# Performance work log

Hardware: AMD Instinct MI355X
Metric: run time of the kernel (lower is better)

Reference implementation:

```python
import jax, jax.numpy as jnp
from jax import lax

D_MODEL = 2048
BATCH = 2
SEQ = 8192
DEPTH = 4
DEC_BATCH = 16
DEC_SEQ = 64

CHUNK = 64
N_MIXERS = 2
N_RWKV_LAYERS = (DEPTH + 1) // 2
N_GLA_LAYERS = DEPTH // 2
RWKV_HEAD = 64
RWKV_HEADS = D_MODEL // RWKV_HEAD
RWKV_DECAY_LORA = 96
RWKV_AAA_LORA = 96
RWKV_MV_LORA = 64
RWKV_GATE_LORA = 256
RWKV_GN_EPS = 64e-5
GLA_HEADS = 4
GLA_DK = D_MODEL // 2
GLA_DV = D_MODEL
GLA_HEAD_K = GLA_DK // GLA_HEADS
GLA_HEAD_V = GLA_DV // GLA_HEADS
GLA_GATE_RANK = 16
GLA_GATE_NORMALIZER = 16.0
GLA_NORM_EPS = 1e-5
FFN_HIDDEN = 5632
CONV_WIDTH = 3
NORM_EPS = 1e-6


def rmsnorm(x, g):
    xf = x.astype(jnp.float32)
    y = xf * lax.rsqrt(jnp.mean(xf * xf, axis=-1, keepdims=True) + NORM_EPS)
    return y.astype(x.dtype) * g


def _wkv7_step(S, inp):
    r, d, k, v, kk, a = inp
    sa = jnp.einsum('bhvk,bhk->bhv', S, -kk)
    S = S * d[:, :, None, :] + sa[..., None] * (kk * a)[:, :, None, :] + v[..., None] * k[:, :, None, :]
    o = jnp.einsum('bhvk,bhk->bhv', S, r)
    return S, o


def rwkv7_time_mix(x, x_prev, wkv0, v_first, vres, mix, w0, w1, w2, a0, a1, a2,
                   g1, g2, k_k, k_a, r_k, wr, wk, wv, wo, lnx_w, lnx_b):
    B, T, D = x.shape
    H, N = RWKV_HEADS, RWKV_HEAD
    xx = jnp.concatenate([x_prev[:, None, :].astype(x.dtype), x[:, :-1, :]], axis=1) - x
    xr, xw, xk, xv, xa, xg = [x + xx * mix[m] for m in range(6)]
    r = xr @ wr
    w = -jax.nn.softplus(-(w0 + jnp.tanh(xw @ w1) @ w2)) - 0.5
    k = xk @ wk
    v = xv @ wv
    if vres is None:
        v_first = v
    else:
        v0, v1, v2 = vres
        v = v + (v_first - v) * jax.nn.sigmoid(v0 + (xv @ v1) @ v2)
    a = jax.nn.sigmoid(a0 + (xa @ a1) @ a2)
    g = jax.nn.sigmoid(xg @ g1) @ g2
    kk = (k * k_k).reshape(B, T, H, N).astype(jnp.float32)
    kk = kk / jnp.maximum(jnp.sqrt(jnp.sum(kk * kk, axis=-1, keepdims=True)), 1e-12)
    k = k * (1 + (a - 1) * k_a)
    heads = lambda t: t.reshape(B, T, H, N).astype(jnp.float32)
    rh, kh, vh, ah = heads(r), heads(k), heads(v), heads(a)
    dh = jnp.exp(-jnp.exp(heads(w)))
    tmaj = lambda t: jnp.moveaxis(t, 1, 0)
    S, o = lax.scan(_wkv7_step, wkv0.astype(jnp.float32),
                    (tmaj(rh), tmaj(dh), tmaj(kh), tmaj(vh), tmaj(kk), tmaj(ah)))
    o = jnp.moveaxis(o, 0, 1)
    mu = jnp.mean(o, axis=-1, keepdims=True)
    var = jnp.mean(jnp.square(o - mu), axis=-1, keepdims=True)
    o = ((o - mu) * lax.rsqrt(var + RWKV_GN_EPS)).reshape(B, T, D).astype(x.dtype) * lnx_w + lnx_b
    bonus = (jnp.sum(rh * kh * r_k, axis=-1, keepdims=True) * vh).reshape(B, T, D).astype(x.dtype)
    out = ((o + bonus) * g) @ wo
    return out, x[:, -1, :], S.astype(wkv0.dtype), v_first


def gla_chunked(q, k, v, g, S0):
    B, H, T, DK = q.shape
    C = min(CHUNK, T)
    n = T // C
    blk = lambda t: jnp.moveaxis(t.reshape(B, H, n, C, t.shape[-1]), 2, 0)
    causal = jnp.tril(jnp.ones((C, C), dtype=bool))

    def step(S, inp):
        qc, kc, vc, gc = inp
        cum = jnp.cumsum(gc, axis=-2)
        last = cum[:, :, -1:, :]
        qe = qc * jnp.exp(cum)
        ke = kc * jnp.exp(-cum)
        scores = jnp.where(causal, jnp.einsum('bhid,bhjd->bhij', qe, ke), 0.0)
        o = jnp.einsum('bhij,bhjv->bhiv', scores, vc) + jnp.einsum('bhid,bhdv->bhiv', qe, S)
        S = S * jnp.exp(last)[:, :, 0, :, None] + jnp.einsum('bhjd,bhjv->bhdv', kc * jnp.exp(last - cum), vc)
        return S, o

    S, o = lax.scan(step, S0, (blk(q), blk(k), blk(v), blk(g)))
    o = jnp.moveaxis(o, 0, 2).reshape(B, H, T, v.shape[-1])
    return o, S


def gla_time_mix(x, S0, w_in, gk_w2, gk_b, head_norm, wo):
    B, T, D = x.shape
    proj = x @ w_in
    q, k, v, gate, lr = jnp.split(
        proj, [GLA_DK, 2 * GLA_DK, 2 * GLA_DK + GLA_DV, 2 * GLA_DK + 2 * GLA_DV], axis=-1)
    gk = jax.nn.log_sigmoid((lr @ gk_w2 + gk_b).astype(jnp.float32)) / GLA_GATE_NORMALIZER
    hk = lambda t: t.reshape(B, T, GLA_HEADS, GLA_HEAD_K).transpose(0, 2, 1, 3).astype(jnp.float32)
    qh = hk(q) * GLA_HEAD_K ** -0.5
    kh, gh = hk(k), hk(gk)
    vh = v.reshape(B, T, GLA_HEADS, GLA_HEAD_V).transpose(0, 2, 1, 3).astype(jnp.float32)
    o, S = gla_chunked(qh, kh, vh, gh, S0.astype(jnp.float32))
    o = o * lax.rsqrt(jnp.mean(o * o, axis=-1, keepdims=True) + GLA_NORM_EPS)
    o = o.transpose(0, 2, 1, 3).astype(x.dtype) * head_norm
    o = o.reshape(B, T, GLA_DV) * jax.nn.silu(gate)
    return o @ wo, S.astype(S0.dtype)


def conv_ffn(x, conv_state, w_up, conv_w, conv_b, w_down):
    T = x.shape[1]
    u = x @ w_up
    up = jnp.concatenate([conv_state.astype(u.dtype), u], axis=1)
    c = conv_b + sum(conv_w[i] * up[:, i:i + T] for i in range(CONV_WIDTH))
    val, gate = jnp.split(c, 2, axis=-1)
    return (jax.nn.silu(gate) * val) @ w_down, up[:, T:]


def run_trunk(x, shift_st, wkv_st, gla_st, conv_st, prm):
    new_shift, new_wkv, new_gla, new_conv = [], [], [], []
    v_first = None
    for i in range(DEPTH):
        h = rmsnorm(x, prm['norm_mix'][i])
        j = i // N_MIXERS
        if i % N_MIXERS == 0:
            vres = None if j == 0 else (prm['rwkv_v0'][j - 1], prm['rwkv_v1'][j - 1], prm['rwkv_v2'][j - 1])
            out, s_shift, s_wkv, v_first = rwkv7_time_mix(
                h, shift_st[j], wkv_st[j], v_first, vres, prm['rwkv_mix'][j],
                prm['rwkv_w0'][j], prm['rwkv_w1'][j], prm['rwkv_w2'][j],
                prm['rwkv_a0'][j], prm['rwkv_a1'][j], prm['rwkv_a2'][j],
                prm['rwkv_g1'][j], prm['rwkv_g2'][j], prm['rwkv_k_k'][j], prm['rwkv_k_a'][j],
                prm['rwkv_r_k'][j], prm['rwkv_wr'][j], prm['rwkv_wk'][j], prm['rwkv_wv'][j],
                prm['rwkv_wo'][j], prm['rwkv_lnx_w'][j], prm['rwkv_lnx_b'][j])
            new_shift.append(s_shift)
            new_wkv.append(s_wkv)
        else:
            out, s_gla = gla_time_mix(h, gla_st[j], prm['gla_w_in'][j], prm['gla_gk_w2'][j],
                                      prm['gla_gk_b'][j], prm['gla_head_norm'][j], prm['gla_wo'][j])
            new_gla.append(s_gla)
        x = x + out
        h = rmsnorm(x, prm['norm_ffn'][i])
        out, s_conv = conv_ffn(h, conv_st[i], prm['ffn_w_up'][i], prm['ffn_conv_w'][i],
                               prm['ffn_conv_b'][i], prm['ffn_w_down'][i])
        new_conv.append(s_conv)
        x = x + out
    y = rmsnorm(x, prm['norm_final'])
    return y, jnp.stack(new_shift), jnp.stack(new_wkv), jnp.stack(new_gla), jnp.stack(new_conv)


def setup_inputs(seed: int = 0) -> dict:
    key = jax.random.key(seed)
    ks = jax.random.split(key, 40)
    f32 = jnp.float32
    nrm = lambda k, shape, s: jax.random.normal(k, shape, f32) * s
    LA, LB, D, H, N, F2 = N_RWKV_LAYERS, N_GLA_LAYERS, D_MODEL, RWKV_HEADS, RWKV_HEAD, 2 * FFN_HIDDEN
    w_in_cols = 2 * GLA_DK + 2 * GLA_DV + GLA_GATE_RANK
    conv_shift = jnp.zeros((CONV_WIDTH, F2), f32).at[CONV_WIDTH - 1].set(1.0)
    return {
        'x_prompt': nrm(ks[0], (BATCH, SEQ, D), 1.0),
        'x_sample': nrm(ks[1], (DEC_BATCH, DEC_SEQ, D), 1.0),
        'state_rwkv_shift': nrm(ks[2], (LA, DEC_BATCH, D), 1.0),
        'state_rwkv_wkv': nrm(ks[3], (LA, DEC_BATCH, H, N, N), 0.2),
        'state_gla': nrm(ks[4], (LB, DEC_BATCH, GLA_HEADS, GLA_HEAD_K, GLA_HEAD_V), 0.1),
        'state_ffn_conv': nrm(ks[5], (DEPTH, DEC_BATCH, CONV_WIDTH - 1, F2), 1.0),
        'norm_mix': 1.0 + nrm(ks[6], (DEPTH, D), 0.02),
        'norm_ffn': 1.0 + nrm(ks[7], (DEPTH, D), 0.02),
        'norm_final': 1.0 + nrm(ks[8], (D,), 0.02),
        'rwkv_mix': jax.random.uniform(ks[9], (LA, 6, D), f32),
        'rwkv_w0': jax.random.uniform(ks[10], (LA, D), f32, -6.0, -1.0),
        'rwkv_w1': nrm(ks[11], (LA, D, RWKV_DECAY_LORA), D ** -0.5),
        'rwkv_w2': nrm(ks[12], (LA, RWKV_DECAY_LORA, D), 0.1 * RWKV_DECAY_LORA ** -0.5),
        'rwkv_a0': nrm(ks[13], (LA, D), 0.1),
        'rwkv_a1': nrm(ks[14], (LA, D, RWKV_AAA_LORA), D ** -0.5),
        'rwkv_a2': nrm(ks[15], (LA, RWKV_AAA_LORA, D), 0.1 * RWKV_AAA_LORA ** -0.5),
        'rwkv_v0': nrm(ks[16], (LA - 1, D), 0.1),
        'rwkv_v1': nrm(ks[17], (LA - 1, D, RWKV_MV_LORA), D ** -0.5),
        'rwkv_v2': nrm(ks[18], (LA - 1, RWKV_MV_LORA, D), 0.1 * RWKV_MV_LORA ** -0.5),
        'rwkv_g1': nrm(ks[19], (LA, D, RWKV_GATE_LORA), D ** -0.5),
        'rwkv_g2': nrm(ks[20], (LA, RWKV_GATE_LORA, D), RWKV_GATE_LORA ** -0.5),
        'rwkv_k_k': 0.85 + nrm(ks[21], (LA, D), 0.05),
        'rwkv_k_a': 1.0 + nrm(ks[22], (LA, D), 0.05),
        'rwkv_r_k': nrm(ks[23], (LA, H, N), 0.1),
        'rwkv_wr': nrm(ks[24], (LA, D, D), D ** -0.5),
        'rwkv_wk': nrm(ks[25], (LA, D, D), D ** -0.5),
        'rwkv_wv': nrm(ks[26], (LA, D, D), D ** -0.5),
        'rwkv_wo': nrm(ks[27], (LA, D, D), 0.5 * D ** -0.5),
        'rwkv_lnx_w': 1.0 + nrm(ks[28], (LA, D), 0.02),
        'rwkv_lnx_b': nrm(ks[29], (LA, D), 0.01),
        'gla_w_in': nrm(ks[30], (LB, D, w_in_cols), D ** -0.5),
        'gla_gk_w2': nrm(ks[31], (LB, GLA_GATE_RANK, GLA_DK), GLA_GATE_RANK ** -0.5),
        'gla_gk_b': nrm(ks[32], (LB, GLA_DK), 0.1),
        'gla_head_norm': 1.0 + nrm(ks[33], (LB, GLA_HEAD_V), 0.02),
        'gla_wo': nrm(ks[34], (LB, GLA_DV, D), 0.5 * GLA_DV ** -0.5),
        'ffn_w_up': nrm(ks[35], (DEPTH, D, F2), D ** -0.5),
        'ffn_conv_w': conv_shift + nrm(ks[36], (DEPTH, CONV_WIDTH, F2), 0.3),
        'ffn_conv_b': nrm(ks[37], (DEPTH, F2), 0.01),
        'ffn_w_down': nrm(ks[38], (DEPTH, FFN_HIDDEN, D), 0.5 * FFN_HIDDEN ** -0.5),
    }
# ... rest of the reference not shown
```

## Files before the change

kernel.hip:

```cpp
#include <hip/hip_runtime.h>
#include <hip/hip_cooperative_groups.h>
#include <cstdio>
#include <cstdint>
namespace cg = cooperative_groups;

#define LAS __attribute__((address_space(3)))
typedef unsigned short bf16_t;
typedef short bf16x8 __attribute__((ext_vector_type(8)));
typedef float f32x4 __attribute__((ext_vector_type(4)));
typedef float f32x16 __attribute__((ext_vector_type(16)));
typedef unsigned u32x4 __attribute__((ext_vector_type(4)));
typedef unsigned u32x2 __attribute__((ext_vector_type(2)));

constexpr int DM = 2048, MROWS = 17408, MPROMPT = 16384;
constexpr int FH = 5632, F2 = 11264;
constexpr int LDS_BYTES = 147456;
constexpr size_t MiB = 1u << 20;
constexpr size_t WS_WT = 1 * MiB;
constexpr size_t WS_A = 411 * MiB;
constexpr size_t WS_B = 819 * MiB;
constexpr size_t WS_VF = 1227 * MiB;
constexpr size_t WS_END = 1295 * MiB;
constexpr size_t ACT = (size_t)MROWS * DM;
constexpr size_t RW_SZ = (size_t)7168 * 2048 + (size_t)8192 * 256 + (size_t)2048 * 2048;
// ... 412 lines not shown
#pragma unroll
                        for (int i = 0; i < 8; ++i) { kk[i] = k[i] * k_k[col + i]; ss += kk[i] * kk[i]; }
                        ss = sum8(ss, lane);
                        const float inv = 1.f / fmaxf(sqrtf(ss), 1e-12f);
                        float rk = 0.f;
#pragma unroll
                        for (int i = 0; i < 8; ++i) { kk[i] *= inv; bb[i] = kk[i] * a[i]; km[i] = k[i] * (1.f + (a[i] - 1.f) * k_a[col + i]); rk += r[i] * km[i] * r_k[col + i]; }
                        rk = sum8(rk, lane);
                        if ((tid & 7) == 0) RK[(size_t)(r0 + st) * 32 + h] = rk;
                        *(LAS f32x4*)(LB + st * 64 + c0) = d0; *(LAS f32x4*)(LB + st * 64 + c0 + 4) = d1;
#pragma unroll
                        for (int i = 0; i < 8; i += 2) { const unsigned pk = cvt_pk_bf16(v[i], v[i + 1]); VTs[(c0 + i) * 72 + st] = (bf16_t)(pk & 0xffffu); VTs[(c0 + i + 1) * 72 + st] = (bf16_t)(pk >> 16); }
                    }
                    S1_BAR;
                    {
                        const int cc_ = tid & 63, tq_ = tid >> 6; float pf[8]; float run = 0.f;
#pragma unroll
                        for (int j = 0; j < 8; ++j) { run += LB[(8 * tq_ + j) * 64 + cc_]; pf[j] = run; }
                        AAB[tq_ * 64 + cc_] = run;
                        S1_BAR;
                        float ofs = 0.f;
#pragma unroll
                        for (int g = 0; g < 7; ++g) ofs += (g < tq_) ? AAB[g * 64 + cc_] : 0.f;
#pragma unroll
                        for (int j = 0; j < 8; ++j) LB[(8 * tq_ + j) * 64 + cc_] = pf[j] + ofs;
                    }
                    S1_BAR;
                    {
                        float ah[8], bh[8], kh[8], rh[8];
#pragma unroll
                        for (int i = 0; i < 8; ++i) { const float Lt = LB[st * 64 + c0 + i]; const float e3 = __expf(Lt), e2 = __expf(-Lt), e1 = __expf(Lt - ld[i]);
                            ah[i] = -kk[i] * e1; bh[i] = bb[i] * e2; kh[i] = km[i] * e2; rh[i] = r[i] * e3;
                            if (st == 63) { DTS[c0 + i] = e3; DTg[(size_t)item * 64 + c0 + i] = e3; } }
                        *(LAS u32x4*)(AH + st * 72 + c0) = pack8(ah); *(LAS u32x4*)(RH + st * 72 + c0) = pack8(rh);
                        *(LAS u32x4*)(BH + st * 72 + c0) = pack8(bh); *(LAS u32x4*)(KH + st * 72 + c0) = pack8(kh);
#pragma unroll
                        for (int i = 0; i < 8; i += 2) { const unsigned p1 = cvt_pk_bf16(bh[i], bh[i + 1]), p2 = cvt_pk_bf16(kh[i], kh[i + 1]);
                            BHT[(c0 + i) * 72 + st] = (bf16_t)(p1 & 0xffffu); BHT[(c0 + i + 1) * 72 + st] = (bf16_t)(p1 >> 16);
                            KHT[(c0 + i) * 72 + st] = (bf16_t)(p2 & 0xffffu); KHT[(c0 + i + 1) * 72 + st] = (bf16_t)(p2 >> 16); }
                    }
                    S1_BAR;
                    {
                        const int mi = wave & 3, rowsel = mi >> 1, tt = mi & 1;
#pragma unroll
                        for (int nn = 0; nn < 2; ++nn) {
                            const int colsel = wave >> 2, stl = nn; const int ni = 2 * colsel + nn;
                            f32x16 acc;
#pragma unroll
                            for (int i = 0; i < 16; ++i) acc[i] = 0.f;
                            if (stl <= tt) {
#pragma unroll
                                for (int ks = 0; ks < 4; ++ks) {
                                    const bf16x8 a = *(const LAS bf16x8*)(AH + (mi * 32 + l32) * 72 + ks * 16 + hl * 8);
                                    const bf16x8 b = *(const LAS bf16x8*)(BH + (ni * 32 + l32) * 72 + ks * 16 + hl * 8);
                                    acc = __builtin_amdgcn_mfma_f32_32x32x16_bf16(a, b, acc, 0, 0, 0);
                                }
                            }
#pragma unroll
                            for (int i = 0; i < 16; ++i) {
                                const int t = tt * 32 + crow(i, hl), s = stl * 32 + l32;
                                const bool keep = rowsel ? (s <= t) : (s < t);
                                const float val = keep ? acc[i] : 0.f;
                                if (rowsel == 0 && colsel == 0) AAB[t * 64 + s] = val;
                                else { LAS bf16_t* dst = (rowsel == 0) ? AAK : (colsel == 0 ? ARB : ARK); dst[t * 72 + s] = (bf16_t)(cvt_pk_bf16(val, 0.f) & 0xffffu); }
                            }
                        }
                    }
                    S1_BAR;
                    if (wave < 4) {
                        const int mt = wave >> 1, nt = wave & 1;
                        f32x16 acc;
#pragma unroll
                        for (int i = 0; i < 16; ++i) acc[i] = 0.f;
#pragma unroll
                        for (int ks = 0; ks < 4; ++ks) {
                            const bf16x8 a = *(const LAS bf16x8*)(AAK + (mt * 32 + l32) * 72 + ks * 16 + hl * 8);
                            const bf16x8 b = *(const LAS bf16x8*)(VTs + (nt * 32 + l32) * 72 + ks * 16 + hl * 8);
                            acc = __builtin_amdgcn_mfma_f32_32x32x16_bf16(a, b, acc, 0, 0, 0);
                        }
#pragma unroll
                        for (int i = 0; i < 16; ++i) LB[(mt * 32 + crow(i, hl)) * 64 + nt * 32 + l32] = acc[i];
                    }
                    S1_BAR;
                    if (tid < 128) {
                        float Xc[64];
#pragma unroll
                        for (int t = 0; t < 64; ++t) Xc[t] = 0.f;
#pragma clang loop unroll(full)
                        for (int t = 0; t < 64; ++t) {
                            const float va_ = bf2f(AH[t * 72 + (tid & 63)]), vb_ = LB[t * 64 + (tid & 63)];
                            float a0 = (tid < 64) ? va_ : vb_;
                            float a1 = 0.f, a2 = 0.f, a3 = 0.f;
#pragma clang loop unroll(full)
                            for (int s4 = 0; s4 < t; s4 += 4) { const f32x4 w = *(const LAS f32x4*)(AAB + t * 64 + s4);
                                a0 += w[0] * Xc[s4]; a1 += w[1] * Xc[s4 + 1]; a2 += w[2] * Xc[s4 + 2]; a3 += w[3] * Xc[s4 + 3]; }
                            Xc[t] = (a0 + a1) + (a2 + a3);
                            asm volatile("" : "+v"(Xc[t]));
                        }
#pragma unroll
                        for (int q = 0; q < 8; ++q) { float f8[8];
#pragma unroll
                            for (int i = 0; i < 8; ++i) f8[i] = Xc[q * 8 + i];
                            *(LAS u32x4*)(XT + tid * 72 + q * 8) = pack8(f8); }
                    }
                    S1_BAR;
                    {
                        const int kind = wave >> 2, mt = (wave & 3) >> 1, nt = wave & 1;
                        {
                            const LAS bf16_t* Ap = (kind == 0 ? ARB : BHT) + (mt * 32 + l32) * 72; const LAS bf16_t* Bp = XT + (nt * 32 + l32) * 72;
                            f32x16 acc;
#pragma unroll
                            for (int i = 0; i < 16; ++i) acc[i] = 0.f;
#pragma unroll
                            for (int ks = 0; ks < 4; ++ks) acc = __builtin_amdgcn_mfma_f32_32x32x16_bf16(*(const LAS bf16x8*)(Ap + ks * 16 + hl * 8), *(const LAS bf16x8*)(Bp + ks * 16 + hl * 8), acc, 0, 0, 0);
                            bf16_t* dstb = (kind == 0) ? Rb : Kb;
#pragma unroll
                            for (int i = 0; i < 16; ++i) { const int rr = mt * 32 + crow(i, hl), cc = nt * 32 + l32;
                                float val = acc[i];
                                if (kind == 0) val += bf2f(RH[rr * 72 + cc]); else val *= DTS[rr];
                                dstb[(size_t)(r0 + rr) * DM + h * 64 + cc] = (bf16_t)(cvt_pk_bf16(val, 0.f) & 0xffffu); }
                        }
                        {
                            const LAS bf16_t* A1 = (kind == 0 ? ARB : BHT) + (mt * 32 + l32) * 72; const LAS bf16_t* A2 = (kind == 0 ? ARK : KHT) + (mt * 32 + l32) * 72;
                            const LAS bf16_t* B1 = XT + (64 + nt * 32 + l32) * 72; const LAS bf16_t* B2 = VTs + (nt * 32 + l32) * 72;
                            f32x16 acc;
#pragma unroll
                            for (int i = 0; i < 16; ++i) acc[i] = 0.f;
#pragma unroll
                            for (int ks = 0; ks < 4; ++ks) acc = __builtin_amdgcn_mfma_f32_32x32x16_bf16(*(const LAS bf16x8*)(A1 + ks * 16 + hl * 8), *(const LAS bf16x8*)(B1 + ks * 16 + hl * 8), acc, 0, 0, 0);
#pragma unroll
                            for (int ks = 0; ks < 4; ++ks) acc = __builtin_amdgcn_mfma_f32_32x32x16_bf16(*(const LAS bf16x8*)(A2 + ks * 16 + hl * 8), *(const LAS bf16x8*)(B2 + ks * 16 + hl * 8), acc, 0, 0, 0);
                            float* dstf = (kind == 0) ? Obuf : DD;
#pragma unroll
                            for (int i = 0; i < 16; ++i) { const int rr = mt * 32 + crow(i, hl), cc = nt * 32 + l32;
                                float val = acc[i]; if (kind == 1) val *= DTS[rr];
                                dstf[(size_t)(r0 + rr) * DM + h * 64 + cc] = val; }
                        }
                    }
                    S1_BAR;
                }
            }
            fast_grid_barrier((unsigned*)ldp(tab, 40), tab);
#undef S1_BAR
#undef S1_FETCH
            {
                PHASE_IDS BASES RWKV_PTRS
                const float* DTg = (const float*)(RB + 208 * MiB);
                const int l32 = lane & 31, hl = lane >> 5;
                const int q = wave * G + blockIdx.x;
                if (q < 1152) {
                    const bool prompt = q < 128; int b, h, vh, chunk0, nch;
                    if (prompt) { const int chain = q & 63; b = chain >> 5; h = chain & 31; vh = q >> 6; chunk0 = b * 128; nch = 128; }
                    else { const int sq = q - 128; const int chain = sq >> 1; b = chain >> 5; h = chain & 31; vh = sq & 1; chunk0 = 256 + b; nch = 1; }
                    const int colb = h * 64, vcol = colb + 32 * vh + l32;
                    f32x16 S0, S1;
                    if (prompt) {
#pragma unroll
                        for (int i = 0; i < 16; ++i) { S0[i] = 0.f; S1[i] = 0.f; }
                    } else {
                        const float* s0 = IN(3) + ((((size_t)jl * 16 + b) * 32 + h) * 64 + (32 * vh + l32)) * 64;
#pragma unroll
                        for (int i = 0; i < 16; ++i) { S0[i] = s0[crow(i, hl)]; S1[i] = s0[32 + crow(i, hl)]; }
                    }
                    bf16x8 gf[2][2][2]; f32x16 n0, n1; f32x4 dt_[2][4];
#define S2_COMPUTE(cc) do { const int _r0 = (chunk0 + (cc)) * 64; \
                        u32x4 w00, w01, w10, w11; \
                        w00.x = cvt_pk_bf16(S0[0], S0[1]); w00.y = cvt_pk_bf16(S0[2], S0[3]); w00.z = cvt_pk_bf16(S0[4], S0[5]); w00.w = cvt_pk_bf16(S0[6], S0[7]); \
                        w01.x = cvt_pk_bf16(S0[8], S0[9]); w01.y = cvt_pk_bf16(S0[10], S0[11]); w01.z = cvt_pk_bf16(S0[12], S0[13]); w01.w = cvt_pk_bf16(S0[14], S0[15]); \
                        w10.x = cvt_pk_bf16(S1[0], S1[1]); w10.y = cvt_pk_bf16(S1[2], S1[3]); w10.z = cvt_pk_bf16(S1[4], S1[5]); w10.w = cvt_pk_bf16(S1[6], S1[7]); \
                        w11.x = cvt_pk_bf16(S1[8], S1[9]); w11.y = cvt_pk_bf16(S1[10], S1[11]); w11.z = cvt_pk_bf16(S1[12], S1[13]); w11.w = cvt_pk_bf16(S1[14], S1[15]); \
                        const bf16x8 sb00 = __builtin_bit_cast(bf16x8, w00), sb01 = __builtin_bit_cast(bf16x8, w01), sb10 = __builtin_bit_cast(bf16x8, w10), sb11 = __builtin_bit_cast(bf16x8, w11); \
                        n0 = __builtin_amdgcn_mfma_f32_32x32x16_bf16(gf[0][0][0], sb00, n0, 0, 0, 0); n1 = __builtin_amdgcn_mfma_f32_32x32x16_bf16(gf[1][0][0], sb00, n1, 0, 0, 0); \
                        n0 = __builtin_amdgcn_mfma_f32_32x32x16_bf16(gf[0][0][1], sb01, n0, 0, 0, 0); n1 = __builtin_amdgcn_mfma_f32_32x32x16_bf16(gf[1][0][1], sb01, n1, 0, 0, 0); \
                        n0 = __builtin_amdgcn_mfma_f32_32x32x16_bf16(gf[0][1][0], sb10, n0, 0, 0, 0); n1 = __builtin_amdgcn_mfma_f32_32x32x16_bf16(gf[1][1][0], sb10, n1, 0, 0, 0); \
                        n0 = __builtin_amdgcn_mfma_f32_32x32x16_bf16(gf[0][1][1], sb11, n0, 0, 0, 0); n1 = __builtin_amdgcn_mfma_f32_32x32x16_bf16(gf[1][1][1], sb11, n1, 0, 0, 0); \
                        { unsigned char* _sp = (unsigned char*)DD + ((size_t)(_r0 + l32) * DM + colb + 32 * vh) * 4 + 8 * hl; \
                          *(u32x2*)(_sp + 0) = (u32x2){w00.x, w00.y}; *(u32x2*)(_sp + 16) = (u32x2){w00.z, w00.w}; *(u32x2*)(_sp + 32) = (u32x2){w01.x, w01.y}; *(u32x2*)(_sp + 48) = (u32x2){w01.z, w01.w}; \
                          *(u32x2*)(_sp + 64) = (u32x2){w10.x, w10.y}; *(u32x2*)(_sp + 80) = (u32x2){w10.z, w10.w}; *(u32x2*)(_sp + 96) = (u32x2){w11.x, w11.y}; *(u32x2*)(_sp + 112) = (u32x2){w11.z, w11.w}; } \
                        _Pragma("unroll") for (int i = 0; i < 16; ++i) { S0[i] = S0[i] * dt_[0][i >> 2][i & 3] + n0[i]; S1[i] = S1[i] * dt_[1][i >> 2][i & 3] + n1[i]; } \
                    } while (0)
                    if (prompt) {
                        LAS float* dtl = (LAS float*)((LAS unsigned char*)lds);
                        LAS unsigned char* ring = (LAS unsigned char*)lds + 32768;
                        for (int i = lane; i < 128 * 16; i += 64) *(LAS f32x4*)(dtl + i * 4) = *(const f32x4*)(DTg + ((size_t)(chunk0 + (i >> 4)) * 32 + h) * 64 + (i & 15) * 4);
#define S2_DMA(cc) do { const int _r0 = (chunk0 + (cc)) * 64; LAS unsigned char* _s = ring + ((cc) & 3) * 16384; \
                            _Pragma("unroll") for (int j = 0; j < 8; ++j) { const int _row = 8 * j + (lane >> 3); const int _p = (lane & 7) ^ (_row & 7); \
// ... 190 lines not shown
#pragma unroll
                            for (int e = 0; e < 2; ++e) {
                                const int t = half * 32 + tt + e; const float cum = cumv[tt + e] + offc;
                                const size_t po = (size_t)(r0 + t) * 6144 + h * 256 + d;
                                const float q = bf2f(PROJ[po]), k = bf2f(PROJ[po + 1024]);
                                const float qe = q * __expf(cum), ke = k * __expf(-cum); kd2[e] = k * __expf(last - cum);
                                const unsigned pq = cvt_pk_bf16(qe, ke);
                                qeS[t * 264 + d] = (bf16_t)(pq & 0xffffu); keS[t * 264 + d] = (bf16_t)(pq >> 16);
                                QE[((base * 8 + (d >> 5)) * 64 + t) * 32 + (d & 31)] = (bf16_t)(pq & 0xffffu);
                            }
                            kdp[tt >> 1] = cvt_pk_bf16(kd2[0], kd2[1]);
                        }
                        u32x4* kdst = (u32x4*)(KDT + (base * 256 + d) * 64 + half * 32);
                        kdst[0] = (u32x4){kdp[0], kdp[1], kdp[2], kdp[3]}; kdst[1] = (u32x4){kdp[4], kdp[5], kdp[6], kdp[7]};
                        kdst[2] = (u32x4){kdp[8], kdp[9], kdp[10], kdp[11]}; kdst[3] = (u32x4){kdp[12], kdp[13], kdp[14], kdp[15]};
                    }
                    __syncthreads();
                    if (wave < 4) {
                        const int mi = wave >> 1, ni = wave & 1, l32 = lane & 31, hl = lane >> 5;
                        f32x16 cacc;
#pragma unroll
                        for (int i = 0; i < 16; ++i) cacc[i] = 0.f;
#pragma unroll
                        for (int kk = 0; kk < 16; ++kk) {
                            const bf16x8 a = *(const bf16x8*)(qeS + (mi * 32 + l32) * 264 + kk * 16 + hl * 8);
                            const bf16x8 b = *(const bf16x8*)(keS + (ni * 32 + l32) * 264 + kk * 16 + hl * 8);
                            cacc = __builtin_amdgcn_mfma_f32_32x32x16_bf16(a, b, cacc, 0, 0, 0);
                        }
#pragma unroll
                        for (int i = 0; i < 16; ++i) { const int ii = mi * 32 + crow(i, hl), jj = ni * 32 + l32;
                            const float v = (jj <= ii) ? cacc[i] : 0.f; SC[base * 4096 + ii * 64 + jj] = (bf16_t)(cvt_pk_bf16(v, 0.f) & 0xffffu); }
                    }
                    __syncthreads();
                    for (int q = tid; q < 4096; q += 512) { const int t = q >> 6, cc = (q & 63) * 8;
                        *(u32x4*)(vS + t * 520 + cc) = *(const u32x4*)(PROJ + (size_t)(r0 + t) * 6144 + 2048 + h * 512 + cc); }
                    __syncthreads();
                    {
                        const int dv = tid; u32x4* vdst = (u32x4*)(VT + (base * 512 + dv) * 64);
#pragma unroll
                        for (int q = 0; q < 8; ++q) {
                            unsigned w[4];
#pragma unroll
                            for (int e = 0; e < 4; ++e) { const unsigned lo = vS[(q * 8 + 2 * e) * 520 + dv], hi = vS[(q * 8 + 2 * e + 1) * 520 + dv]; w[e] = lo | (hi << 16); }
                            vdst[q] = (u32x4){w[0], w[1], w[2], w[3]};
                        }
                    }
                    __syncthreads();
                }
            }
            fast_grid_barrier((unsigned*)ldp(tab, 40), tab);
            {
                PHASE_IDS BASES GLA_PTRS
                float* red = (float*)lds;
                const int l32 = lane & 31, hl = lane >> 5;
#pragma unroll 1
                for (int u = blockIdx.x; u < 1152; u += G) {
                    const bool prompt = u < 128; int b, h, s, cg0, nch, row0;
                    if (prompt) { const int pair = u & 7; b = pair >> 2; h = pair & 3; s = u >> 3; cg0 = b * 128; nch = 128; row0 = b * 8192; }
                    else { const int su = u - 128; b = su >> 6; h = (su >> 4) & 3; s = su & 15; cg0 = 256 + b; nch = 1; row0 = MPROMPT + b * 64; }
                    f32x16 S;
                    if (prompt) {
#pragma unroll
                        for (int i = 0; i < 16; ++i) S[i] = 0.f;
                    } else {
                        const float* s0 = IN(4) + ((((size_t)jl * 16 + b) * 4 + h) * 256) * 512;
#pragma unroll
                        for (int i = 0; i < 16; ++i) S[i] = s0[(size_t)(32 * wave + crow(i, hl)) * 512 + 32 * s + l32];
                    }
                    const int mtw = wave & 1, ksw = wave >> 1;
                    bf16x8 ka[4], vb[4], qf[2][2], scf; f32x4 el[4];
#define GL_LD_Q(cc) do { const size_t _base = (size_t)(cg0 + (cc)) * 4 + h; const int _r0 = row0 + (cc) * 64; const bf16_t* _sc = SC + _base * 4096; \
                        _Pragma("unroll") for (int mt = 0; mt < 2; ++mt) _Pragma("unroll") for (int s2 = 0; s2 < 2; ++s2) { const bf16_t* _pq = QE + ((_base * 8 + wave) * 64 + mt * 32 + l32) * 32 + 16 * s2 + 4 * hl; \
                            const u32x2 _lo = *(const u32x2*)_pq, _hi = *(const u32x2*)(_pq + 8); qf[mt][s2] = __builtin_bit_cast(bf16x8, (u32x4){_lo.x, _lo.y, _hi.x, _hi.y}); } \
                        scf = *(const bf16x8*)(_sc + (mtw * 32 + l32) * 64 + 16 * ksw + 8 * hl); } while (0)
#define GL_LD_E(cc) do { const size_t _base = (size_t)(cg0 + (cc)) * 4 + h; \
                        _Pragma("unroll") for (int g = 0; g < 4; ++g) el[g] = *(const f32x4*)(EL + _base * 256 + 32 * wave + 8 * g + 4 * hl); } while (0)
#define GL_LD_K(cc) do { const size_t _base = (size_t)(cg0 + (cc)) * 4 + h; const bf16_t* _kdt = KDT + _base * 256 * 64; const bf16_t* _vt = VT + _base * 512 * 64; \
                        _Pragma("unroll") for (int ks = 0; ks < 4; ++ks) { ka[ks] = *(const bf16x8*)(_kdt + (32 * wave + l32) * 64 + 16 * ks + 8 * hl); vb[ks] = *(const bf16x8*)(_vt + (32 * s + l32) * 64 + 16 * ks + 8 * hl); } } while (0)
                    GL_LD_Q(0); GL_LD_E(0); GL_LD_K(0);
                    f32x4 osum = (f32x4){0.f, 0.f, 0.f, 0.f}; float* optr = nullptr;
#pragma unroll 1
                    for (int c = 0; c < nch; ++c) {
                        const int r0 = row0 + c * 64; const int cn = (c + 1 < nch) ? c + 1 : c;
                        asm volatile("" : "+v"(vb[3]), "+v"(ka[3]));
                        if (c > 0) *(f32x4*)optr = osum;
                        u32x4 sp0, sp1;
                        sp0.x = cvt_pk_bf16(S[0], S[1]); sp0.y = cvt_pk_bf16(S[2], S[3]); sp0.z = cvt_pk_bf16(S[4], S[5]); sp0.w = cvt_pk_bf16(S[6], S[7]);
                        sp1.x = cvt_pk_bf16(S[8], S[9]); sp1.y = cvt_pk_bf16(S[10], S[11]); sp1.z = cvt_pk_bf16(S[12], S[13]); sp1.w = cvt_pk_bf16(S[14], S[15]);
                        const bf16x8 sb0 = __builtin_bit_cast(bf16x8, sp0), sb1 = __builtin_bit_cast(bf16x8, sp1);
                        const bf16x8 vbw = ksw == 0 ? vb[0] : ksw == 1 ? vb[1] : ksw == 2 ? vb[2] : vb[3];
#pragma unroll
                        for (int mt = 0; mt < 2; ++mt) { f32x16 oo;
#pragma unroll
                            for (int i = 0; i < 16; ++i) oo[i] = 0.f;
                            oo = __builtin_amdgcn_mfma_f32_32x32x16_bf16(qf[mt][0], sb0, oo, 0, 0, 0); oo = __builtin_amdgcn_mfma_f32_32x32x16_bf16(qf[mt][1], sb1, oo, 0, 0, 0);
                            if (mtw == mt) oo = __builtin_amdgcn_mfma_f32_32x32x16_bf16(scf, vbw, oo, 0, 0, 0);
#pragma unroll
                            for (int q = 0; q < 16; ++q) red[(wave * 32 + mt * 16 + q) * 64 + lane] = oo[q]; }
                        GL_LD_Q(cn);
#pragma unroll
                        for (int i = 0; i < 16; ++i) S[i] *= el[i >> 2][i & 3];
                        GL_LD_E(cn);
#pragma unroll
                        for (int ks = 0; ks < 4; ++ks) S = __builtin_amdgcn_mfma_f32_32x32x16_bf16(ka[ks], vb[ks], S, 0, 0, 0);
                        GL_LD_K(cn);
                        asm volatile("s_waitcnt lgkmcnt(0)" ::: "memory"); __builtin_amdgcn_s_barrier(); asm volatile("" ::: "memory");
                        { const int q = tid >> 4, lg = tid & 15; f32x4 sum = (f32x4){0.f, 0.f, 0.f, 0.f};
#pragma unroll
                          for (int w = 0; w < 8; ++w) sum += *(const f32x4*)(red + (w * 32 + q) * 64 + 4 * lg);
                          const int mt = q >> 4, reg = q & 15, L = 4 * lg; const int i = mt * 32 + crow(reg, L >> 5), dv = L & 31;
                          osum = sum; optr = O + (size_t)(r0 + i) * DM + h * 512 + 32 * s + dv; }
                        asm volatile("s_waitcnt lgkmcnt(0)" ::: "memory"); __builtin_amdgcn_s_barrier(); asm volatile("" ::: "memory");
                    }
                    *(f32x4*)optr = osum;
#undef GL_LD_Q
#undef GL_LD_E
#undef GL_LD_K
                    float* dst = OUTP + (prompt ? O_PGLA + ((((size_t)jl * 2 + b) * 4 + h) * 256) * 512 : O_SGLA + ((((size_t)jl * 16 + b) * 4 + h) * 256) * 512);
#pragma unroll
                    for (int i = 0; i < 16; ++i) dst[(size_t)(32 * wave + crow(i, hl)) * 512 + 32 * s + l32] = S[i];
                }
            }
            fast_grid_barrier((unsigned*)ldp(tab, 40), tab);
            {
                PHASE_IDS BASES GLA_PTRS
                const float* hn = IN(33) + (size_t)jl * 512;
                for (int row = gw; row < MROWS; row += NGW) {
#pragma unroll
                    for (int h = 0; h < 4; ++h) {
                        const float* op = O + (size_t)row * DM + h * 512 + lane * 8;
                        const f32x4 a = *(const f32x4*)op, b = *(const f32x4*)(op + 4);
                        float ss = a[0] * a[0] + a[1] * a[1] + a[2] * a[2] + a[3] * a[3] + b[0] * b[0] + b[1] * b[1] + b[2] * b[2] + b[3] * b[3];
                        const float rs = rsqrtf(wave_sum(ss, lane) * (1.f / 512.f) + 1e-5f);
                        float gt[8]; unpack8(*(const u32x4*)(PROJ + (size_t)row * 6144 + 4096 + h * 512 + lane * 8), gt);
                        const f32x4 n0 = *(const f32x4*)(hn + lane * 8), n1 = *(const f32x4*)(hn + lane * 8 + 4);
                        float y[8];
#pragma unroll
                        for (int i = 0; i < 4; ++i) { y[i] = a[i] * rs * n0[i] * (gt[i] * sigmoidf_(gt[i])); y[4 + i] = b[i] * rs * n1[i] * (gt[4 + i] * sigmoidf_(gt[4 + i])); }
                        *(u32x4*)(Y + (size_t)row * DM + h * 512 + lane * 8) = pack8(y);
                    }
                }
            }
            fast_grid_barrier((unsigned*)ldp(tab, 40), tab);
            {
                BASES GLA_PTRS
                pg8::Gemm g{Y, GO, MROWS, 2048, 2048, 0, 0};
                pg8::StaticOrder S; S.init(g.M, g.N, G, (int)blockIdx.x, g.K, 4);
                pg8::Epi<FRes> E{FRes{X, (float*)(RA + 272 * MiB)}};
                pg8::gemm_phase(ldsl, g, S, E);
                fast_grid_barrier((unsigned*)ldp(tab, 40), tab);
                {
                    PHASE_IDS
                    const float* PART = (const float*)(RA + 272 * MiB); const int ntail = S.nwg - S.nFull;
                    if (S.S > 1) for (int idx = gtid; idx < ntail * 16384; idx += NT) {
                        const int tl = idx >> 14, r = (idx >> 6) & 255, c4 = idx & 63; int pm, pn; S.tile_pmpn(S.nFull + tl, pm, pn);
                        f32x4* xp = (f32x4*)(X + (size_t)(pm * 256 + r) * DM + pn * 256 + c4 * 4); f32x4 acc = *xp;
#pragma unroll
                        for (int part = 0; part < 4; ++part) acc += *(const f32x4*)(PART + (size_t)(part * 32 + tl) * 65536 + r * 256 + c4 * 4);
                        *xp = acc; }
                }
            }
            fast_grid_barrier((unsigned*)ldp(tab, 40), tab);
        }
        {
            { PHASE_IDS BASES FFN_PTRS
            const float* gf = IN(7) + (size_t)layer * DM;
            for (int row = gw; row < MROWS; row += NGW) {
                const f32x4* xr = (const f32x4*)(X + (size_t)row * DM) + lane; f32x4 x[8]; float ss = 0.f;
#pragma unroll
                for (int q = 0; q < 8; ++q) { x[q] = xr[64 * q]; ss += x[q][0] * x[q][0] + x[q][1] * x[q][1] + x[q][2] * x[q][2] + x[q][3] * x[q][3]; }
                const float rs = rsqrtf(wave_sum(ss, lane) * (1.f / DM) + 1e-6f);
#pragma unroll
                for (int q = 0; q < 8; ++q) { const f32x4 gg = *((const f32x4*)gf + lane + 64 * q); const f32x4 h = x[q] * rs * gg;
                    u32x2 w; w.x = cvt_pk_bf16(h[0], h[1]); w.y = cvt_pk_bf16(h[2], h[3]); *((u32x2*)(H + (size_t)row * DM) + lane + 64 * q) = w; }
            } }
            fast_grid_barrier((unsigned*)ldp(tab, 40), tab);
            {
                BASES FFN_PTRS
                pg8::Gemm g{H, WU, MROWS, F2, 2048, 0, 0};
                pg8::StaticOrder S; S.init(g.M, g.N, G, (int)blockIdx.x, g.K, 1);
                pg8::Epi<FUp> E{FUp{U, OUTP + O_PCONV + (size_t)layer * 2 * 2 * F2, OUTP + O_SCONV + (size_t)layer * 16 * 2 * F2}};
                pg8::gemm_phase(ldsl, g, S, E);
            }
            fast_grid_barrier((unsigned*)ldp(tab, 40), tab);
            {
                PHASE_IDS BASES FFN_PTRS
                const float* cw = IN(36) + (size_t)layer * 3 * F2; const float* cb = IN(37) + (size_t)layer * F2;
                const float* cst = IN(5) + (size_t)layer * 16 * 2 * F2;
// ... 108 lines not shown
```

Before: 12.08 ms.

## Split RWKV triangular solve across four lanes and reorder GLA chunk loop

The RWKV chunk's 64-step triangular forward substitution used to run on 128 threads, each owning a full column. It now uses all threads, with four lanes per column, each accumulating a strided quarter of the dot product and combining the partials via DPP cross-lane adds. This shortens the serial per-thread dependency chain. In the GLA chunk loop, the state decay/update MFMAs and the next-chunk E/K loads are moved ahead of the output MFMAs, and the two output accumulators are computed together before the LDS stores. The aim is better overlap of loads with matrix work, at the cost of more live registers.

```diff
diff --git a/kernel.hip b/kernel.hip
--- a/kernel.hip
+++ b/kernel.hip
@@ -518,26 +518,28 @@
                         for (int i = 0; i < 16; ++i) LB[(mt * 32 + crow(i, hl)) * 64 + nt * 32 + l32] = acc[i];
                     }
                     S1_BAR;
-                    if (tid < 128) {
-                        float Xc[64];
-#pragma unroll
-                        for (int t = 0; t < 64; ++t) Xc[t] = 0.f;
+                    {
+                        const int colx = tid >> 2, par = tid & 3;
+                        float Xp[4][4];
+#pragma unroll
+                        for (int i = 0; i < 4; ++i) { Xp[i][0] = 0.f; Xp[i][1] = 0.f; Xp[i][2] = 0.f; Xp[i][3] = 0.f; }
 #pragma clang loop unroll(full)
                         for (int t = 0; t < 64; ++t) {
-                            const float va_ = bf2f(AH[t * 72 + (tid & 63)]), vb_ = LB[t * 64 + (tid & 63)];
-                            float a0 = (tid < 64) ? va_ : vb_;
+                            const float va_ = bf2f(AH[t * 72 + (colx & 63)]), vb_ = LB[t * 64 + (colx & 63)];
+                            float a0 = par ? 0.f : ((colx < 64) ? va_ : vb_);
                             float a1 = 0.f, a2 = 0.f, a3 = 0.f;
 #pragma clang loop unroll(full)
-                            for (int s4 = 0; s4 < t; s4 += 4) { const f32x4 w = *(const LAS f32x4*)(AAB + t * 64 + s4);
-                                a0 += w[0] * Xc[s4]; a1 += w[1] * Xc[s4 + 1]; a2 += w[2] * Xc[s4 + 2]; a3 += w[3] * Xc[s4 + 3]; }
-                            Xc[t] = (a0 + a1) + (a2 + a3);
-                            asm volatile("" : "+v"(Xc[t]));
+                            for (int i = 0; 16 * i < t; ++i) { const f32x4 w = *(const LAS f32x4*)(AAB + t * 64 + 16 * i + 4 * par);
+                                a0 += w[0] * Xp[i][0]; a1 += w[1] * Xp[i][1]; a2 += w[2] * Xp[i][2]; a3 += w[3] * Xp[i][3]; }
+                            float val = (a0 + a1) + (a2 + a3);
+                            val += __builtin_bit_cast(float, __builtin_amdgcn_update_dpp(0, __builtin_bit_cast(int, val), 0xB1, 0xf, 0xf, false));
+                            val += __builtin_bit_cast(float, __builtin_amdgcn_update_dpp(0, __builtin_bit_cast(int, val), 0x4E, 0xf, 0xf, false));
+                            Xp[t >> 4][t & 3] = (par == ((t >> 2) & 3)) ? val : Xp[t >> 4][t & 3];
+                            asm volatile("" : "+v"(Xp[t >> 4][t & 3]));
                         }
 #pragma unroll
-                        for (int q = 0; q < 8; ++q) { float f8[8];
-#pragma unroll
-                            for (int i = 0; i < 8; ++i) f8[i] = Xc[q * 8 + i];
-                            *(LAS u32x4*)(XT + tid * 72 + q * 8) = pack8(f8); }
+                        for (int i = 0; i < 4; ++i) { u32x2 w; w.x = cvt_pk_bf16(Xp[i][0], Xp[i][1]); w.y = cvt_pk_bf16(Xp[i][2], Xp[i][3]);
+                            *(LAS u32x2*)(XT + colx * 72 + 16 * i + 4 * par) = w; }
                     }
                     S1_BAR;
                     {
@@ -894,7 +896,7 @@
 #pragma unroll 1
                     for (int c = 0; c < nch; ++c) {
                         const int r0 = row0 + c * 64; const int cn = (c + 1 < nch) ? c + 1 : c;
-                        asm volatile("" : "+v"(vb[3]), "+v"(ka[3]));
+                        asm volatile("" : "+v"(scf), "+v"(vb[3]));
                         if (c > 0) *(f32x4*)optr = osum;
                         u32x4 sp0, sp1;
                         sp0.x = cvt_pk_bf16(S[0], S[1]); sp0.y = cvt_pk_bf16(S[2], S[3]); sp0.z = cvt_pk_bf16(S[4], S[5]); sp0.w = cvt_pk_bf16(S[6], S[7]);
@@ -902,20 +904,19 @@
                         const bf16x8 sb0 = __builtin_bit_cast(bf16x8, sp0), sb1 = __builtin_bit_cast(bf16x8, sp1);
                         const bf16x8 vbw = ksw == 0 ? vb[0] : ksw == 1 ? vb[1] : ksw == 2 ? vb[2] : vb[3];
 #pragma unroll
-                        for (int mt = 0; mt < 2; ++mt) { f32x16 oo;
-#pragma unroll
-                            for (int i = 0; i < 16; ++i) oo[i] = 0.f;
-                            oo = __builtin_amdgcn_mfma_f32_32x32x16_bf16(qf[mt][0], sb0, oo, 0, 0, 0); oo = __builtin_amdgcn_mfma_f32_32x32x16_bf16(qf[mt][1], sb1, oo, 0, 0, 0);
-                            if (mtw == mt) oo = __builtin_amdgcn_mfma_f32_32x32x16_bf16(scf, vbw, oo, 0, 0, 0);
-#pragma unroll
-                            for (int q = 0; q < 16; ++q) red[(wave * 32 + mt * 16 + q) * 64 + lane] = oo[q]; }
+                        for (int i = 0; i < 16; ++i) S[i] *= el[i >> 2][i & 3];
+#pragma unroll
+                        for (int ks = 0; ks < 4; ++ks) S = __builtin_amdgcn_mfma_f32_32x32x16_bf16(ka[ks], vb[ks], S, 0, 0, 0);
+                        GL_LD_E(cn); GL_LD_K(cn);
+                        f32x16 oo0, oo1;
+#pragma unroll
+                        for (int i = 0; i < 16; ++i) { oo0[i] = 0.f; oo1[i] = 0.f; }
+                        oo0 = __builtin_amdgcn_mfma_f32_32x32x16_bf16(qf[0][0], sb0, oo0, 0, 0, 0); oo0 = __builtin_amdgcn_mfma_f32_32x32x16_bf16(qf[0][1], sb1, oo0, 0, 0, 0);
+                        oo1 = __builtin_amdgcn_mfma_f32_32x32x16_bf16(qf[1][0], sb0, oo1, 0, 0, 0); oo1 = __builtin_amdgcn_mfma_f32_32x32x16_bf16(qf[1][1], sb1, oo1, 0, 0, 0);
+                        if (mtw == 0) oo0 = __builtin_amdgcn_mfma_f32_32x32x16_bf16(scf, vbw, oo0, 0, 0, 0); else oo1 = __builtin_amdgcn_mfma_f32_32x32x16_bf16(scf, vbw, oo1, 0, 0, 0);
                         GL_LD_Q(cn);
 #pragma unroll
-                        for (int i = 0; i < 16; ++i) S[i] *= el[i >> 2][i & 3];
-                        GL_LD_E(cn);
-#pragma unroll
-                        for (int ks = 0; ks < 4; ++ks) S = __builtin_amdgcn_mfma_f32_32x32x16_bf16(ka[ks], vb[ks], S, 0, 0, 0);
-                        GL_LD_K(cn);
+                        for (int q = 0; q < 16; ++q) { red[(wave * 32 + q) * 64 + lane] = oo0[q]; red[(wave * 32 + 16 + q) * 64 + lane] = oo1[q]; }
                         asm volatile("s_waitcnt lgkmcnt(0)" ::: "memory"); __builtin_amdgcn_s_barrier(); asm volatile("" ::: "memory");
                         { const int q = tid >> 4, lg = tid & 15; f32x4 sum = (f32x4){0.f, 0.f, 0.f, 0.f};
 #pragma unroll
```

Result: no change. 11.91 ms (-1.4%).
